# Performance work log

Measured on AMD Instinct MI355X. Metric: run time of the kernel, lower is better.

## Reference

```python
"""Two-layer hybrid bidirectional encoder trunk with parallel head groups (Hymba-style).

Each layer: x <- x + RMSNorm_post( W_out . concat[ attn_group, conv_group, sgu_group ] ),
where all groups read RMSNorm_pre(x) through ONE combined input projection whose columns are
partitioned among the groups, and each group output is multiplied by its own SiLU gate path
(Mamba-style widening) before the shared output projection.
  attn_group : GQA (8 q heads / 2 kv heads, head_dim 64), per-head RMS-normalised q/k,
               2-D axial rotary (row = t // GRID_W on dims 0..31, column = t % GRID_W on dims 32..63),
               bidirectional softmax, swept in 128-query blocks.
  conv_group : Conformer convolution module: GLU -> centred depthwise conv (width 31) ->
               LayerNorm over channels -> swish (its final pointwise projection = its rows of W_out).
  sgu_group  : chunked gMLP spatial gating unit: u * (W_s LN(v) + b) with a full (bidirectional)
               128x128 position-mixing matrix per head inside each 128-token chunk.
Inputs:  x (BATCH, SEQ, D_MODEL) float32 and per-layer parameters stacked on a leading DEPTH axis.
Output:  (BATCH, SEQ, D_MODEL).
"""
import jax, jax.numpy as jnp
from jax import lax

D_MODEL = 1024
BATCH = 2
SEQ = 16384
DEPTH = 2

HEAD_DIM = 64
GRID_W = 64
EPS = 1e-6

ATT_HEADS = 8
ATT_KV_HEADS = 2
ATT_WIDTH = ATT_HEADS * HEAD_DIM
KV_WIDTH = ATT_KV_HEADS * HEAD_DIM
Q_BLOCK = 128
ROPE_THETA = 10000.0
ROPE_AXIS_DIM = HEAD_DIM // 2

CONV_GROUPS = 4
CONV_WIDTH = CONV_GROUPS * HEAD_DIM
CONV_KERNEL = 31

SG_HEADS = 4
SG_WIDTH = SG_HEADS * HEAD_DIM
SG_CHUNK = 128

D_MIX = ATT_WIDTH + CONV_WIDTH + SG_WIDTH

IN_SPLIT_SIZES = (
    ATT_WIDTH,
    KV_WIDTH,
    KV_WIDTH,
    ATT_WIDTH,
    2 * CONV_WIDTH,
    CONV_WIDTH,
    SG_WIDTH,
    SG_WIDTH,
    SG_WIDTH,
)
D_IN = sum(IN_SPLIT_SIZES)


def _split_points():
    pts, acc = [], 0
    for s in IN_SPLIT_SIZES[:-1]:
        acc += s
        pts.append(acc)
    return pts


def rms_norm(x, g):
    xf = x.astype(jnp.float32)
    y = xf * lax.rsqrt(jnp.mean(xf * xf, axis=-1, keepdims=True) + EPS) * g.astype(jnp.float32)
    return y.astype(x.dtype)


def layer_norm(x, g, b):
    xf = x.astype(jnp.float32)
    mu = jnp.mean(xf, axis=-1, keepdims=True)
    xc = xf - mu
    var = jnp.mean(xc * xc, axis=-1, keepdims=True)
    y = xc * lax.rsqrt(var + EPS) * g.astype(jnp.float32) + b.astype(jnp.float32)
    return y.astype(x.dtype)


def rope_1d(x, pos):
    d = x.shape[-1]
    half = d // 2
    inv_freq = ROPE_THETA ** (-jnp.arange(half, dtype=jnp.float32) / half)
    ang = pos[:, None] * inv_freq[None, :]
    cos = jnp.cos(ang)[:, None, :]
    sin = jnp.sin(ang)[:, None, :]
    xf = x.astype(jnp.float32)
    x1, x2 = xf[..., :half], xf[..., half:]
    out = jnp.concatenate([x1 * cos - x2 * sin, x2 * cos + x1 * sin], axis=-1)
    return out.astype(x.dtype)


def axial_rope(x, row, col):
    return jnp.concatenate([rope_1d(x[..., :ROPE_AXIS_DIM], row),
                            rope_1d(x[..., ROPE_AXIS_DIM:], col)], axis=-1)


def attention_group(q, k, v):
    B, S = q.shape[0], q.shape[1]
    G = ATT_HEADS // ATT_KV_HEADS
    nblk = S // Q_BLOCK
    qb = q.reshape(B, nblk, Q_BLOCK, ATT_KV_HEADS, G, HEAD_DIM).transpose(1, 0, 3, 4, 2, 5)
    kt = k.transpose(0, 2, 1, 3)
    vt = v.transpose(0, 2, 1, 3)
    scale = HEAD_DIM ** -0.5

    def one_block(qi):
        s = jnp.einsum('bkgqd,bksd->bkgqs', qi, kt, preferred_element_type=jnp.float32) * scale
        p = jax.nn.softmax(s, axis=-1)
        return jnp.einsum('bkgqs,bksd->bkgqd', p.astype(vt.dtype), vt)

    o = lax.map(one_block, qb)
    return o.transpose(1, 0, 4, 2, 3, 5).reshape(B, S, ATT_WIDTH)


def conv_group(a, dw_w, dw_b, ln_g, ln_b):
    h = a[..., :CONV_WIDTH] * jax.nn.sigmoid(a[..., CONV_WIDTH:])
    pad = CONV_KERNEL // 2
    h = lax.conv_general_dilated(
        h, dw_w[:, None, :].astype(h.dtype), window_strides=(1,), padding=[(pad, pad)],
        dimension_numbers=('NWC', 'WIO', 'NWC'), feature_group_count=CONV_WIDTH) + dw_b
    h = layer_norm(h, ln_g, ln_b)
    return jax.nn.silu(h)


def spatial_gating_group(u, v, ln_g, ln_b, w_s, b_s):
    B, S = u.shape[0], u.shape[1]
    u = jax.nn.gelu(u, approximate=False)
    v = layer_norm(jax.nn.gelu(v, approximate=False), ln_g, ln_b)
    n = S // SG_CHUNK
    vc = v.reshape(B, n, SG_CHUNK, SG_HEADS, HEAD_DIM)
    mixed = jnp.einsum('hpq,bnqhd->bnphd', w_s, vc) + b_s.T[None, None, :, :, None]
    return u * mixed.reshape(B, S, SG_WIDTH)


def setup_inputs(seed: int = 0) -> dict:
    key = jax.random.key(seed)
    ks = jax.random.split(key, 16)
    f32 = jnp.float32
    x = jax.random.normal(ks[0], (BATCH, SEQ, D_MODEL), f32)
    pre_norm = 1.0 + 0.05 * jax.random.normal(ks[1], (DEPTH, D_MODEL), f32)
    post_norm = 1.0 + 0.05 * jax.random.normal(ks[2], (DEPTH, D_MODEL), f32)
    w_in = jax.random.normal(ks[3], (DEPTH, D_MODEL, D_IN), f32) * D_MODEL ** -0.5
    w_out = jax.random.normal(ks[4], (DEPTH, D_MIX, D_MODEL), f32) * D_MIX ** -0.5
    q_norm = 1.0 + 0.05 * jax.random.normal(ks[5], (DEPTH, HEAD_DIM), f32)
    k_norm = 1.0 + 0.05 * jax.random.normal(ks[6], (DEPTH, HEAD_DIM), f32)
    conv_dw = jax.random.normal(ks[7], (DEPTH, CONV_KERNEL, CONV_WIDTH), f32) * CONV_KERNEL ** -0.5
    conv_dw_b = 0.02 * jax.random.normal(ks[8], (DEPTH, CONV_WIDTH), f32)
    conv_ln_g = 1.0 + 0.05 * jax.random.normal(ks[9], (DEPTH, CONV_WIDTH), f32)
    conv_ln_b = 0.02 * jax.random.normal(ks[10], (DEPTH, CONV_WIDTH), f32)
    sg_ln_g = 1.0 + 0.05 * jax.random.normal(ks[11], (DEPTH, SG_WIDTH), f32)
    sg_ln_b = 0.02 * jax.random.normal(ks[12], (DEPTH, SG_WIDTH), f32)
    sg_w = jax.random.normal(ks[13], (DEPTH, SG_HEADS, SG_CHUNK, SG_CHUNK), f32) * SG_CHUNK ** -0.5
    sg_b = 1.0 + 0.1 * jax.random.normal(ks[14], (DEPTH, SG_HEADS, SG_CHUNK), f32)
    return {"x": x, "pre_norm": pre_norm, "post_norm": post_norm, "w_in": w_in, "w_out": w_out,
            "q_norm": q_norm, "k_norm": k_norm, "conv_dw": conv_dw, "conv_dw_b": conv_dw_b,
            "conv_ln_g": conv_ln_g, "conv_ln_b": conv_ln_b, "sg_ln_g": sg_ln_g, "sg_ln_b": sg_ln_b,
            "sg_w": sg_w, "sg_b": sg_b}


def reference(x, pre_norm, post_norm, w_in, w_out, q_norm, k_norm, conv_dw, conv_dw_b,
              conv_ln_g, conv_ln_b, sg_ln_g, sg_ln_b, sg_w, sg_b):
    B, S = x.shape[0], x.shape[1]
    rows = S // GRID_W
    row = jnp.repeat(jnp.arange(rows, dtype=jnp.int32), GRID_W).astype(jnp.float32)
    col = jnp.tile(jnp.arange(GRID_W, dtype=jnp.int32), rows).astype(jnp.float32)
    split_pts = _split_points()

    for l in range(DEPTH):
        h = rms_norm(x, pre_norm[l])
        proj = jnp.einsum('bsd,de->bse', h, w_in[l])
        q, k, v, g_att, a_conv, g_conv, u_sg, v_sg, g_sg = jnp.split(proj, split_pts, axis=-1)

        q = axial_rope(rms_norm(q.reshape(B, S, ATT_HEADS, HEAD_DIM), q_norm[l]), row, col)
        k = axial_rope(rms_norm(k.reshape(B, S, ATT_KV_HEADS, HEAD_DIM), k_norm[l]), row, col)
        v = v.reshape(B, S, ATT_KV_HEADS, HEAD_DIM)
        att = attention_group(q, k, v) * jax.nn.silu(g_att)

        cnv = conv_group(a_conv, conv_dw[l], conv_dw_b[l], conv_ln_g[l], conv_ln_b[l]) * jax.nn.silu(g_conv)

        sgu = spatial_gating_group(u_sg, v_sg, sg_ln_g[l], sg_ln_b[l], sg_w[l], sg_b[l]) * jax.nn.silu(g_sg)

        mix = jnp.einsum('bse,ed->bsd', jnp.concatenate([att, cnv, sgu], axis=-1), w_out[l])
        x = x + rms_norm(mix, post_norm[l])
    return x
```

## Files before the change

kernel.hip:

```cpp
#include <hip/hip_runtime.h>
#include <hip/hip_cooperative_groups.h>
#include <cstdio>
#include <cstdint>
namespace cg = cooperative_groups;
#include <hip/hip_bf16.h>
#include <cmath>
namespace pg8 {
#define PG8_LAS __attribute__((address_space(3)))
typedef unsigned short bf16_t;
typedef short bf16x8 __attribute__((ext_vector_type(8)));
typedef float f32x4 __attribute__((ext_vector_type(4)));
typedef unsigned u32x4 __attribute__((ext_vector_type(4)));
constexpr int BM = 256, BK = 64, HALF = 128, HTB = HALF * BK * 2  , STAGE_BYTES = 8 * HTB, NXCD = 8, WGM = 8;

__host__ __device__ __forceinline__ int lds_byte(int r, int c) { const int st = (r >> 4) * 2 + (c >> 5), rr = r & 15, cc = c & 31, ob = rr * 64 + cc * 2; return st * 1024 + (ob ^ (((ob >> 9) & 1) << 5)); }
__host__ __device__ __forceinline__ void stage_rc(int b, int& R, int& C) { const int st = b / 1024, sb = b % 1024, swz = sb ^ (((sb >> 9) & 1) << 5); R = (st >> 1) * 16 + swz / 64; C = (st & 1) * 32 + (swz % 64) / 2; }
__host__ __device__ __forceinline__ int perm32(int rho) { const int n = rho >> 4, i = rho & 15; return 8 * (i >> 2) + 4 * n + (i & 3); }

struct Unit { int pm, pn; };
struct Gemm { const bf16_t* A; const bf16_t* Bt; int M, N, K; };

struct StaticOrder {
    int nM, nN, nwg, G, c;
    __host__ __device__ void init(int M, int N, int G_, int c_) { nM = M / BM; nN = N / BM; nwg = nM * nN; G = G_; c = c_; }
    __host__ __device__ bool next(int i, Unit& u) const {
        const long L = (long)i * G + c; if (L >= nwg) return false;
        int wgid = (int)L; { const int q = nwg / NXCD, r = nwg % NXCD, xcd = wgid % NXCD, off = wgid / NXCD; wgid = (xcd < r ? xcd * (q + 1) : r * (q + 1) + (xcd - r) * q) + off; }
        const int nig = WGM * nN, gid = wgid / nig, fm = gid * WGM, gsz = (nM - fm) < WGM ? (nM - fm) : WGM;
        u.pm = fm + ((wgid % nig) % gsz); u.pn = (wgid % nig) / gsz; return true;
    }
    __device__ __forceinline__ void a_ready(const Unit&) const {}
    __device__ __forceinline__ void done(const Unit&) const {}
};

__device__ __forceinline__ unsigned cvt_pk_bf16(float lo, float hi) { unsigned r; asm volatile("v_cvt_pk_bf16_f32 %0, %1, %2" : "=v"(r) : "v"(lo), "v"(hi)); return r; }
typedef float f32x2 __attribute__((ext_vector_type(2)));
__device__ __forceinline__ f32x2 gelu_pk(f32x2 v) {
    const f32x2 av = __builtin_elementwise_abs(v), d = av * 0.2316418882f + 1.0f;
    f32x2 t; t.x = __builtin_amdgcn_rcpf(d.x); t.y = __builtin_amdgcn_rcpf(d.y);
    f32x2 q = t * 0.5307027145f + (-0.7265760135f); q = q * t + 0.7107068705f; q = q * t + (-0.142248368f); q = q * t + 0.127414796f; q = q * t;
    const f32x2 s = (v * v) * (-0.72134752044f);
    f32x2 e; e.x = __builtin_amdgcn_exp2f(s.x); e.y = __builtin_amdgcn_exp2f(s.y);
    const f32x2 m = v * (q * e), r = v - m;
// ... 21 lines not shown
                    if (ACT == 1) { f32x2 a = gelu_pk((f32x2){v0[0], v0[1]}), b = gelu_pk((f32x2){v0[2], v0[3]}), c = gelu_pk((f32x2){v1[0], v1[1]}), d = gelu_pk((f32x2){v1[2], v1[3]});
                        v0 = (f32x4){a.x, a.y, b.x, b.y}; v1 = (f32x4){c.x, c.y, d.x, d.y}; }
                    v0 = v0 * sc; v1 = v1 * sc; u32x4 w; w.x = cvt_pk_bf16(v0[0], v0[1]); w.y = cvt_pk_bf16(v0[2], v0[3]); w.z = cvt_pk_bf16(v1[0], v1[1]); w.w = cvt_pk_bf16(v1[2], v1[3]);
                    *(u32x4*)(rowp + bj * HALF) = w; } }
    }
};
struct EpiProj {
    static constexpr bool PERM = true, AFTER_DRAIN = false;
    bf16_t* Q; bf16_t* KV; bf16_t* R;
    __device__ __forceinline__ void operator()(const f32x4 (&acc)[2][2][4][2], const Unit& u, int wr, int wc, int fr, int fq) const {
        bf16_t* base; int ldc, colt;
        if (u.pn < 2) { base = Q; ldc = 512; colt = u.pn * 256; } else if (u.pn == 2) { base = KV; ldc = 256; colt = 0; } else { base = R; ldc = 2048; colt = (u.pn - 3) * 256; }
        const int row0 = u.pm * BM + wr * 64 + fr; const int col0 = colt + wc * 32 + 8 * fq;
#pragma unroll
        for (int ai = 0; ai < 2; ++ai)
#pragma unroll
            for (int m = 0; m < 4; ++m) { bf16_t* rowp = base + (size_t)(row0 + ai * HALF + m * 16) * ldc + col0;
#pragma unroll
                for (int bj = 0; bj < 2; ++bj) { const f32x4 v0 = acc[ai][bj][m][0], v1 = acc[ai][bj][m][1];
                    u32x4 w; w.x = cvt_pk_bf16(v0[0], v0[1]); w.y = cvt_pk_bf16(v0[2], v0[3]); w.z = cvt_pk_bf16(v1[0], v1[1]); w.w = cvt_pk_bf16(v1[2], v1[3]);
                    *(u32x4*)(rowp + bj * HALF) = w; } }
    }
};
template <class Epi, class Sched, bool ALIGN_EPI = false, bool SP2 = false>
__device__ __forceinline__ void gemm_phase(PG8_LAS unsigned char* lds, const Gemm g, const Sched& S, const Epi& E) {
    int tid_l = threadIdx.x; asm volatile("" : "+v"(tid_l));
    const int tid = tid_l, wid = __builtin_amdgcn_readfirstlane(tid >> 6), lane = tid & 63, wr = wid >> 2, wc = wid & 3, fr = lane & 15, fq = lane >> 4;
    const int K = g.K, nt = K / BK;
    unsigned voffA[2], voffB[2];
#pragma unroll
    for (int i = 0; i < 2; ++i) { int R, C; stage_rc(tid * 16 + i * 8192, R, C); const int Rb = Epi::PERM ? ((R & ~31) + perm32(R & 31)) : R;
        voffA[i] = (unsigned)(R * K + C) * 2u; voffB[i] = (unsigned)(Rb * K + C) * 2u; }
    const size_t kstep = (size_t)(BK * 2);
    const size_t hstep = (size_t)HALF * K * 2;
    const size_t tstep = 2 * hstep;
    const unsigned ldsw = (unsigned)wid * 1024u;
    const int aoff = lds_byte(wr * 64 + fr, fq * 8), boff = lds_byte(wc * 32 + fr, fq * 8);
#define PG8_SA(b, h) (((b) * 2 + (h)) * HTB)
#define PG8_SB(b, h) ((4 + (b) * 2 + (h)) * HTB)
#define PG8_STAGE(bufoff, gbase, voff) do { _Pragma("unroll") for (int _i = 0; _i < 2; ++_i) \
        __builtin_amdgcn_global_load_lds((const unsigned*)((const char*)(gbase) + (voff)[_i]), (PG8_LAS unsigned*)(lds + (bufoff) + ldsw + _i * 8192), 16, 0, 0); } while (0)
#define PG8_LDA(dst, b, h) do { _Pragma("unroll") for (int m = 0; m < 4; ++m) _Pragma("unroll") for (int k = 0; k < 2; ++k) dst[m][k] = *(const PG8_LAS bf16x8*)(lds + PG8_SA(b, h) + aoff + m * 2048 + k * 1024); } while (0)
#define PG8_LDB(dst, b, h) do { _Pragma("unroll") for (int n = 0; n < 2; ++n) _Pragma("unroll") for (int k = 0; k < 2; ++k) dst[n][k] = *(const PG8_LAS bf16x8*)(lds + PG8_SB(b, h) + boff + n * 2048 + k * 1024); } while (0)
#define PG8_MMA(ai, bj, At, Bt) do { __builtin_amdgcn_s_setprio(1); _Pragma("unroll") for (int m = 0; m < 4; ++m) _Pragma("unroll") for (int n = 0; n < 2; ++n) _Pragma("unroll") for (int k = 0; k < 2; ++k) \
        acc[ai][bj][m][n] = __builtin_amdgcn_mfma_f32_16x16x32_bf16(Bt[n][k], At[m][k], acc[ai][bj][m][n], 0, 0, 0); __builtin_amdgcn_s_setprio(0); } while (0)
#define PG8_WAIT_V(n) asm volatile("s_waitcnt vmcnt(" #n ")" ::: "memory")
#define PG8_WAIT_L(n) asm volatile("s_waitcnt lgkmcnt(" #n ")" ::: "memory")
#define PG8_BAR __builtin_amdgcn_s_barrier()
#define PG8_SCHED __builtin_amdgcn_sched_barrier(0)
    Unit cur, nxt; int ui = 0;
    if (!S.next(0, cur)) return;
    f32x4 acc[2][2][4][2];
#pragma unroll
    for (int a = 0; a < 2; ++a)
#pragma unroll
        for (int b = 0; b < 2; ++b)
#pragma unroll
// ... 181 lines not shown
  #define DMA_V(t,slot) glds16(vsrc+(long)(t)*KVBLK*KP,(unsigned)__builtin_amdgcn_readfirstlane(vdst+(slot)))
  const int vb0=(int)(lds0+LDS_V)+((lane>>4)&1)*32+(lane&3)*8+(4*hi+((lane&15)>>2))*64;
  const char*Kbase=shm+LDS_K; bf16x8 kf[8];
  const lds_cptr shm3=(lds_cptr)shm; const lds_cptr kp0=shm3+LDS_K+hi*1024+r32*16; const lds_cptr vp0=shm3+LDS_V+((lane>>4)&1)*32+(lane&3)*8+(4*hi+((lane&15)>>2))*64;
  const int NT=SEQ/KVBLK;
  DMA_K(0,0);DMA_V(0,0);DMA_K(1,SLOTB);
  bf16x8 qr[4];
  #pragma unroll
  for(int d0=0;d0<4;++d0)qr[d0]=*reinterpret_cast<const bf16x8*>(&Qw[(long)r32*QP+d0*16+hi*8]);
  float l_reg=0.f;f32x16 o[2];o[0]=f32x16{};o[1]=f32x16{};f32x16 negm;
  _Pragma("unroll") for(int r=0;r<16;++r)negm[r]=-cshift;
  asm volatile("":"+v"(negm));
  const int qrel=wid*QBLK+r32;
  #define CMASK(P0,P1,t) do{}while(0)
  bool resc=false;
  #define START(P0,P1) do{ const float rm=rowmax(P0,P1); resc=false; \
    { const float dl=rm; mhat=fadd_s(mhat,dl); \
      _Pragma("unroll") for(int r=0;r<16;++r){P0[r]=fsub_s(P0[r],dl);P1[r]=fsub_s(P1[r],dl);} \
      _Pragma("unroll") for(int r=0;r<16;++r)negm[r]=-mhat; asm volatile("":"+v"(negm)); } \
    _Pragma("unroll") for(int r=0;r<16;++r)P0[r]=__builtin_amdgcn_exp2f(P0[r]); }while(0)
  #define RESC() do{ if(resc){ asm volatile("s_waitcnt lgkmcnt(0)":::"memory"); \
      _Pragma("unroll") for(int d_=0;d_<2;++d_) _Pragma("unroll") for(int r=0;r<16;++r)o[d_][r]*=wsf[crow(r,hi)]; } }while(0)
  f32x16 pA0,pA1,pB0,pB1;
  __builtin_amdgcn_s_setprio(1);
  int sl_prev=0,sl_cur=0,sl_next=SLOTB;
  #define ROT() do{sl_prev=sl_cur;sl_cur=sl_next;sl_next=(sl_next==(NSLOT-1)*SLOTB)?0:sl_next+SLOTB;}while(0)
  DMA_K(2,2*SLOTB);
  WAIT_BAR(3);
  qkt(pA0,pA1,Kbase,qr,negm,r32,hi);asm volatile("s_nop 15\n\ts_nop 7":"+v"(pA0),"+v"(pA1));CMASK(pA0,pA1,0);
  _Pragma("unroll") for(int r=0;r<16;++r)pA0[r]=__builtin_amdgcn_exp2f(pA0[r]);
  _Pragma("unroll") for(int r=0;r<16;++r)pA1[r]=__builtin_amdgcn_exp2f(pA1[r]);
  WAIT_BAR(0);
  DMA_K(3,0);DMA_V(1,SLOTB);
  ROT();
  kload8(kf,kp0+sl_cur);
  WAIT_BAR(2);
  s16x4 vlo[8],vhi[8]; u32x4 pw0,pw1,pw2,pw3;
  #define PKW(P,B) cvtpk_s(P[B],P[B+1])
  #define PAF(k) __builtin_bit_cast(bf16x8,pw##k)
  #define VFR(i) (bf16x8){vlo[i][0],vlo[i][1],vlo[i][2],vlo[i][3],vhi[i][0],vhi[i][1],vhi[i][2],vhi[i][3]}
  #define PIN(x) asm volatile("":"+v"(x))
  #define MX3(a,b,c) __builtin_fmaxf(__builtin_fmaxf((a),(b)),(c))
  #define GAPA(MF,A0,A1,A2,A3,W0,W1,PW) do{ __builtin_amdgcn_s_setprio(2); MF; __builtin_amdgcn_s_setprio(1); sacc+=A0; sacc+=A1; sacc+=A2; sacc+=A3; PIN(sacc); W0; W1; PIN(PW); SBAR(); }while(0)
  #define EX(v) __builtin_amdgcn_exp2f(v)
  #define GAPB(MF,X,B) do{ __builtin_amdgcn_s_setprio(0); MF; __builtin_amdgcn_s_setprio(1); X[B]=EX(X[B]); X[B+1]=EX(X[B+1]); X[B+2]=EX(X[B+2]); X[B+3]=EX(X[B+3]); PIN(X); SBAR(); }while(0)
  #define VRD(i) do{ vlo[i]=vtr(vp_+(((i)>>2)*4096+((i)&3)*1024)); vhi[i]=vtr(vp_+(((i)>>2)*4096+((i)&3)*1024+512)); }while(0)
  #define KRD(G,j) do{ if(G){ kload2(kf,kp0+sl_next,j); SBAR(); } }while(0)
  #define STEP(C0,C1,P0,P1,t,GK,GV,GL) do{ SBAR(); \
    const lds_cptr vp_=vp0+sl_prev; \
    VRD(0); SBAR(); float sacc=(P0[0]+P0[1]); \
    GAPA(C0=__builtin_amdgcn_mfma_f32_32x32x16_bf16(kf[0],qr[0],negm,0,0,0), P0[2],P0[3],P0[4],P0[5],     pw0[0]=PKW(P0,0), pw0[1]=PKW(P0,2), pw0); \
    VRD(4); SBAR(); GAPA(C1=__builtin_amdgcn_mfma_f32_32x32x16_bf16(kf[1],qr[0],negm,0,0,0), P0[6],P0[7],P0[8],P0[9],     pw0[2]=PKW(P0,4), pw0[3]=PKW(P0,6), pw0); \
    VRD(1); SBAR(); GAPA(C0=__builtin_amdgcn_mfma_f32_32x32x16_bf16(kf[2],qr[1],C0,0,0,0),   P0[10],P0[11],P0[12],P0[13], pw1[0]=PKW(P0,8), pw1[1]=PKW(P0,10), pw1); \
    VRD(5); SBAR(); GAPA(C1=__builtin_amdgcn_mfma_f32_32x32x16_bf16(kf[3],qr[1],C1,0,0,0),   P0[14],P0[15],P1[0],P1[1],   pw1[2]=PKW(P0,12),pw1[3]=PKW(P0,14), pw1); \
    VRD(2); SBAR(); GAPA(C0=__builtin_amdgcn_mfma_f32_32x32x16_bf16(kf[4],qr[2],C0,0,0,0),   P1[2],P1[3],P1[4],P1[5],     pw2[0]=PKW(P1,0), pw2[1]=PKW(P1,2), pw2); \
    VRD(6); SBAR(); GAPA(C1=__builtin_amdgcn_mfma_f32_32x32x16_bf16(kf[5],qr[2],C1,0,0,0),   P1[6],P1[7],P1[8],P1[9],     pw2[2]=PKW(P1,4), pw2[3]=PKW(P1,6), pw2); \
    VRD(3); SBAR(); GAPA(C0=__builtin_amdgcn_mfma_f32_32x32x16_bf16(kf[6],qr[3],C0,0,0,0),   P1[10],P1[11],P1[12],P1[13], pw3[0]=PKW(P1,8), pw3[1]=PKW(P1,10), pw3); \
    VRD(7); SBAR(); GAPA(C1=__builtin_amdgcn_mfma_f32_32x32x16_bf16(kf[7],qr[3],C1,0,0,0),   P1[14],P1[15],0.f,0.f,       pw3[2]=PKW(P1,12),pw3[3]=PKW(P1,14), pw3); \
    l_reg+=sacc; \
    if(GK){DMA_K((t)+3,sl_cur);} if(GV){DMA_V((t)+1,sl_next);} \
    SBAR(); \
    GAPB(o[0]=__builtin_amdgcn_mfma_f32_32x32x16_bf16(PAF(0),VFR(0),o[0],0,0,0), C0,0); \
    GAPB(o[1]=__builtin_amdgcn_mfma_f32_32x32x16_bf16(PAF(0),VFR(4),o[1],0,0,0), C0,4); \
    KRD(GL,0); GAPB(o[0]=__builtin_amdgcn_mfma_f32_32x32x16_bf16(PAF(1),VFR(1),o[0],0,0,0), C0,8); \
    KRD(GL,1); GAPB(o[1]=__builtin_amdgcn_mfma_f32_32x32x16_bf16(PAF(1),VFR(5),o[1],0,0,0), C0,12); \
    KRD(GL,2); GAPB(o[0]=__builtin_amdgcn_mfma_f32_32x32x16_bf16(PAF(2),VFR(2),o[0],0,0,0), C1,0); \
    KRD(GL,3); GAPB(o[1]=__builtin_amdgcn_mfma_f32_32x32x16_bf16(PAF(2),VFR(6),o[1],0,0,0), C1,4); \
    GAPB(o[0]=__builtin_amdgcn_mfma_f32_32x32x16_bf16(PAF(3),VFR(3),o[0],0,0,0), C1,8); \
// ... 26 lines not shown
  #undef GAPB
  #undef EX
  #undef VRD
  #undef KRD
  #undef STEP
  #undef ENDW
  {auto rr=__builtin_amdgcn_permlane32_swap(__float_as_uint(l_reg),__float_as_uint(l_reg),false,false);l_reg=__uint_as_float(rr[0])+__uint_as_float(rr[1]);}
  if(hi==0)wsf[32+r32]=l_reg;asm volatile("s_waitcnt lgkmcnt(0)":::"memory");
  float rli[16];
  #pragma unroll
  for(int r=0;r<16;++r)rli[r]=__builtin_amdgcn_rcpf(wsf[32+crow(r,hi)]);
  bf16*Ow=O+(rowbase+q0+wid*QBLK)*OP+h*D; const bf16*Gw=G+(rowbase+q0+wid*QBLK)*GP+h*D;
  { bf16*stg=(bf16*)(shm+LDS_OST)+wid*2048;
    #pragma unroll
    for(int r=0;r<16;++r){const int orow=crow(r,hi);
      #pragma unroll
      for(int d0=0;d0<2;++d0)stg[orow*64+d0*32+r32]=__float2bfloat16(o[d0][r]*rli[r]);}
    asm volatile("s_waitcnt lgkmcnt(0)":::"memory");
    #pragma unroll
    for(int i=0;i<4;++i){const int row=i*8+(lane>>3),ch=lane&7; u32x4 v=*(const u32x4*)(stg+row*64+ch*8); const u32x4 g=*(const u32x4*)(Gw+(long)row*GP+ch*8);
      _Pragma("unroll") for(int j=0;j<4;++j){ const float o0=__uint_as_float(v[j]<<16),o1=__uint_as_float(v[j]&0xffff0000u),g0=__uint_as_float(g[j]<<16),g1=__uint_as_float(g[j]&0xffff0000u);
        const float s0=g0*__builtin_amdgcn_rcpf(1.f+__builtin_amdgcn_exp2f(-1.4426950408889634f*g0)),s1=g1*__builtin_amdgcn_rcpf(1.f+__builtin_amdgcn_exp2f(-1.4426950408889634f*g1)); v[j]=cvtpk_s(o0*s0,o1*s1);}
      ATTN_STORE16(Ow+(long)row*OP+ch*8,v);} }
  __builtin_amdgcn_s_setprio(0);
  asm volatile("s_waitcnt lgkmcnt(0)\n\ts_barrier":::"memory");
  #undef DMA_K
  #undef DMA_V
  #undef CMASK
  #undef START
  #undef RESC
  #undef ROT
}
constexpr int ATTN_LDS_BYTES=LDS_BYTES;
struct AttnTensors { const bf16* Q; const bf16* K; const bf16* V; bf16* O; const bf16* G; float cshift; };
struct AttnUnit { int bh; int qb; };
struct StaticOrder {
  int vcu,G;
  __device__ __forceinline__ explicit StaticOrder(int grid,int block):vcu((grid%8==0)?(block%8)*(grid/8)+block/8:block),G(grid){}
  __device__ __forceinline__ bool next(int i,AttnUnit&u)const{ const int NU=BATCH*NHEAD*NQB; const int per=(NU+G-1)/G; if(i>=per)return false; const int id=vcu*per+i; if(id>=NU)return false; u.bh=id/NQB; u.qb=id%NQB; return true; }
  __device__ __forceinline__ void a_ready(const AttnUnit&)const{}
  __device__ __forceinline__ void done(const AttnUnit&)const{}
};
template<class Sched,int THRL=8> __device__ __forceinline__ void attn_phase(char*lds,const AttnTensors&T,const Sched&S){
  AttnUnit u;
  for(int i=0;S.next(i,u);++i){ S.a_ready(u); attn_unit<THRL>(u.bh/NHEAD,u.bh%NHEAD,u.qb,T.Q,T.K,T.V,T.O,T.G,T.cshift,lds); S.done(u); }
}
#undef SBAR
#undef WAIT_BAR
}
#ifndef MK_SPLIT
#define MK_SPLIT 0
#endif
constexpr int NWAVES = 8;
constexpr int BATCH = 2, SEQ = 16384, DMODEL = 1024, M = BATCH * SEQ, DIN = 2816, DEPTH = 2;
constexpr float EPS = 1e-6f;
constexpr int NPHASE = 1 + 5 * DEPTH;
constexpr size_t MiB = 1u << 20;
constexpr size_t WS_TAB = 0;
constexpr size_t WS_CTL = 512 * 1024, CTL_ZERO_BYTES = 16384;
constexpr size_t WS_WIN = 1 * MiB;
constexpr size_t WS_WOUT = 12 * MiB;
constexpr size_t WS_XN = 16 * MiB;
constexpr size_t WS_Q = 80 * MiB;
constexpr size_t WS_KV = 112 * MiB;
constexpr size_t WS_R = 128 * MiB;
constexpr size_t WS_MO = 256 * MiB;
constexpr size_t WS_END = 320 * MiB;
constexpr int LDS_BYTES = 147456;
constexpr int MISC_OFF = 131072 + 320;

#define LAS __attribute__((address_space(3)))
typedef unsigned short bf16;
typedef unsigned u32x4 __attribute__((ext_vector_type(4)));
typedef unsigned u32x2 __attribute__((ext_vector_type(2)));
typedef float f32x4 __attribute__((ext_vector_type(4)));
typedef float f32x2 __attribute__((ext_vector_type(2)));
typedef float f32x16 __attribute__((ext_vector_type(16)));
typedef short bf16x8 __attribute__((ext_vector_type(8)));

__device__ __forceinline__ float bflo(unsigned v) { return __uint_as_float(v << 16); }
__device__ __forceinline__ float bfhi(unsigned v) { return __uint_as_float(v & 0xffff0000u); }
__device__ __forceinline__ float bf1(unsigned short v) { return __uint_as_float(((unsigned)v) << 16); }
__device__ __forceinline__ unsigned pk2(float lo, float hi) { return pg8::cvt_pk_bf16(lo, hi); }
__device__ __forceinline__ float sigmoid_(float x) { return __builtin_amdgcn_rcpf(1.f + __builtin_amdgcn_exp2f(-1.4426950408889634f * x)); }
__device__ __forceinline__ float silu_(float x) { return x * sigmoid_(x); }
__device__ __forceinline__ float gelu_(float v) {
    const float av = __builtin_fabsf(v), t = __builtin_amdgcn_rcpf(av * 0.2316418882f + 1.0f);
    float q = t * 0.5307027145f + (-0.7265760135f); q = q * t + 0.7107068705f; q = q * t + (-0.142248368f); q = q * t + 0.127414796f; q = q * t;
    const float e = __builtin_amdgcn_exp2f((v * v) * (-0.72134752044f));
    const float m = v * (q * e);
// ... 36 lines not shown
            if (mode >= 1) {
                f32x4 y[4]; float ss = 0.f;
#pragma unroll
                for (int j = 0; j < 4; ++j) { const u32x2 w = yw[k][j]; y[j] = (f32x4){bflo(w.x), bfhi(w.x), bflo(w.y), bfhi(w.y)};
                    ss += (y[j].x * y[j].x + y[j].y * y[j].y) + (y[j].z * y[j].z + y[j].w * y[j].w); }
                const float r = 1.0f / sqrtf(wave_sum(ss) * (1.f / DMODEL) + EPS);
#pragma unroll
                for (int j = 0; j < 4; ++j) { const f32x4 g = *(const f32x4*)(gpost + 4 * lane + 256 * j); x[k][j] = x[k][j] + y[j] * r * g;
                    __builtin_nontemporal_store(x[k][j], (f32x4*)(xout + m * DMODEL + 4 * lane + 256 * j)); }
            }
            if (mode <= 1) {
                float ss = 0.f;
#pragma unroll
                for (int j = 0; j < 4; ++j) ss += (x[k][j].x * x[k][j].x + x[k][j].y * x[k][j].y) + (x[k][j].z * x[k][j].z + x[k][j].w * x[k][j].w);
                const float r = 1.0f / sqrtf(wave_sum(ss) * (1.f / DMODEL) + EPS);
#pragma unroll
                for (int j = 0; j < 4; ++j) { const f32x4 g = *(const f32x4*)(gpre + 4 * lane + 256 * j); const f32x4 v = x[k][j] * r * g;
                    u32x2 w; w.x = pk2(v.x, v.y); w.y = pk2(v.z, v.w); *(u32x2*)(xn + m * DMODEL + 4 * lane + 256 * j) = w; }
            }
        }
    }
}

struct ChunkParams { bf16* Q; bf16* KV; const bf16* R; bf16* MIX; const f32x2* tab; const float *q_norm, *k_norm, *conv_dw, *conv_dw_b, *conv_ln_g, *conv_ln_b, *sg_ln_g, *sg_ln_b, *sg_w, *sg_b; };
__device__ __forceinline__ void chunk_phase(LAS unsigned char* lds, const ChunkParams& P, int vcu, int G, int tid_in) {
    int tid = tid_in; asm volatile("" : "+v"(tid));
    int lane = tid & 63, wave = __builtin_amdgcn_readfirstlane(tid >> 6);
#define RELAUNDER() do { asm volatile("" : "+v"(tid)); lane = tid & 63; wave = __builtin_amdgcn_readfirstlane(tid >> 6); } while (0)
    for (int ch = vcu; ch < M / 128; ch += G) {
        RELAUNDER();
        const int row0 = ch * 128, t0 = (ch % (SEQ / 128)) * 128;
        LAS unsigned short* glu = (LAS unsigned short*)lds;
        LAS float* wl = (LAS float*)(lds + 81920);
        LAS f32x2* tabl = (LAS f32x2*)(lds + 116736);
        {
            f32x2 tv[3]; f32x4 wv[4];
#pragma unroll
            for (int k = 0; k < 3; ++k) { const int it = tid + 512 * k; const int e = it >> 4, i = it & 15; const int pos = e < 2 ? (t0 >> 6) + e : e - 2; tv[k] = (it < 66 * 16) ? P.tab[pos * 16 + i] : (f32x2){0.f, 0.f}; }
#pragma unroll
            for (int k = 0; k < 4; ++k) { const int it = tid + 512 * k; wv[k] = (it < 31 * 64) ? ((const f32x4*)P.conv_dw)[it] : (f32x4){0.f, 0.f, 0.f, 0.f}; }
#pragma unroll
            for (int k = 0; k < 3; ++k) { const int it = tid + 512 * k; if (it < 66 * 16) tabl[it] = tv[k]; }
#pragma unroll
            for (int k = 0; k < 4; ++k) { const int it = tid + 512 * k; if (it < 31 * 64) ((LAS f32x4*)wl)[it] = wv[k]; }
        }
        __syncthreads();
        RELAUNDER();
// ... 122 lines not shown
            for (int kk = 0; kk < 8; ++kk) {
                bf16x8 a[2], b[2];
#pragma unroll
                for (int pi = 0; pi < 2; ++pi) { const float* wp = Wh + (size_t)(64 * ph + 32 * pi + r32) * 128 + 16 * kk + 8 * hi; const f32x4 x0 = *(const f32x4*)wp, x1 = *(const f32x4*)(wp + 4);
                    u32x4 pk; pk.x = pk2(x0.x, x0.y); pk.y = pk2(x0.z, x0.w); pk.z = pk2(x1.x, x1.y); pk.w = pk2(x1.z, x1.w); a[pi] = __builtin_bit_cast(bf16x8, pk); }
#pragma unroll
                for (int di = 0; di < 2; ++di) b[di] = *(const LAS bf16x8*)(vT + (64 * hd + 32 * di + r32) * 136 + 16 * kk + 8 * hi);
#pragma unroll
                for (int pi = 0; pi < 2; ++pi)
#pragma unroll
                    for (int di = 0; di < 2; ++di) acc[pi][di] = __builtin_amdgcn_mfma_f32_32x32x16_bf16(a[pi], b[di], acc[pi][di], 0, 0, 0);
            }
            __syncthreads();
            LAS float* stg = (LAS float*)(lds + wave * 16384);
#pragma unroll
            for (int pi = 0; pi < 2; ++pi)
#pragma unroll
                for (int r = 0; r < 16; ++r) { const int pl = 32 * pi + crow_(r, hi); const float bs = P.sg_b[hd * 128 + 64 * ph + pl];
#pragma unroll
                    for (int di = 0; di < 2; ++di) stg[pl * 64 + 32 * di + r32] = acc[pi][di][r] + bs; }
            asm volatile("s_waitcnt lgkmcnt(0)" ::: "memory");
#pragma unroll 1
            for (int ib = 0; ib < 8; ib += 4) {
                const int d0 = (lane & 7) * 8; u32x4 uu[4], gg[4];
#pragma unroll
                for (int k = 0; k < 4; ++k) { const size_t row = (size_t)(row0 + 64 * ph + (ib + k) * 8 + (lane >> 3));
                    uu[k] = *(const u32x4*)(P.R + row * 2048 + 1280 + 64 * hd + d0); gg[k] = *(const u32x4*)(P.R + row * 2048 + 1792 + 64 * hd + d0); }
#pragma unroll
                for (int k = 0; k < 4; ++k) { const int pl = (ib + k) * 8 + (lane >> 3); const size_t row = (size_t)(row0 + 64 * ph + pl);
                    const f32x4 m0 = *(const LAS f32x4*)(stg + pl * 64 + d0), m1 = *(const LAS f32x4*)(stg + pl * 64 + d0 + 4);
                    u32x4 o;
                    o[0] = pk2(gelu_(bflo(uu[k][0])) * m0[0] * silu_(bflo(gg[k][0])), gelu_(bfhi(uu[k][0])) * m0[1] * silu_(bfhi(gg[k][0])));
                    o[1] = pk2(gelu_(bflo(uu[k][1])) * m0[2] * silu_(bflo(gg[k][1])), gelu_(bfhi(uu[k][1])) * m0[3] * silu_(bfhi(gg[k][1])));
                    o[2] = pk2(gelu_(bflo(uu[k][2])) * m1[0] * silu_(bflo(gg[k][2])), gelu_(bfhi(uu[k][2])) * m1[1] * silu_(bfhi(gg[k][2])));
                    o[3] = pk2(gelu_(bflo(uu[k][3])) * m1[2] * silu_(bflo(gg[k][3])), gelu_(bfhi(uu[k][3])) * m1[3] * silu_(bfhi(gg[k][3])));
                    *(u32x4*)(P.MIX + row * 1024 + 768 + 64 * hd + d0) = o;
                    asm volatile("" ::: "memory"); }
            }
        }
        __syncthreads();
    }
}

#define XB_TMO      128
#define XB_XCNT(j)  (256  + 64 * (j))
#define XB_XSUB(j)  (1280 + 64 * (j))
#define XB_XGEN(j)  (2304 + 64 * (j))
#define XB_TOP      3328
#define XB_TOPGEN   3392
#define XCD_BAR_WORDS 3456
#define XB_SPIN_CAP (1u << 18)

__device__ __forceinline__ unsigned xb_ld(unsigned* p)              { return __hip_atomic_load(p, __ATOMIC_RELAXED, __HIP_MEMORY_SCOPE_AGENT); }
__device__ __forceinline__ unsigned xb_add(unsigned* p, unsigned v) { return __hip_atomic_fetch_add(p, v, __ATOMIC_RELAXED, __HIP_MEMORY_SCOPE_AGENT); }
__device__ __forceinline__ unsigned xb_xcc_id() { return (unsigned)__builtin_amdgcn_s_getreg((3 << 11) | 20) & 0xFu; }
#define XB_SPIN(cond, bar) do { unsigned _sp = 0; while (cond) { __builtin_amdgcn_s_sleep(1); \
    if ((++_sp & 255u) == 0u) { if (xb_ld(&(bar)[XB_TMO])) break; if (_sp > XB_SPIN_CAP) { atomicAdd(&(bar)[XB_TMO], 1u); break; } } } } while (0)

// ... 76 lines not shown
#if MK_SPLIT
#define SEAM(k) do { } while (0)
#else
#define SEAM(k) do { if (IN(k) && IN((k) + 1)) { xcd_barrier(bar); } } while (0)
#endif
    if (IN(0)) {
        LAS float* scr = (LAS float*)(L + wave * 16384);
        constexpr int I_IN = (DMODEL / 64) * (DIN / 32), I_OUT = (DMODEL / 64) * (DMODEL / 32), I_L = I_IN + I_OUT;
        for (int it = gw; it < DEPTH * I_L; it += NGW) { const int l = it / I_L, r = it - l * I_L;
            if (r < I_IN) p0_transpose_item(w_in + (size_t)l * DMODEL * DIN, DMODEL, DIN, WIN_T + (size_t)l * DIN * DMODEL, scr, r, lane);
            else p0_transpose_item(w_out + (size_t)l * DMODEL * DMODEL, DMODEL, DMODEL, WOUT_T + (size_t)l * DMODEL * DMODEL, scr, r - I_IN, lane); }
        for (int idx = bx * (NWAVES * 64) + tid; idx < 256 * 16; idx += G * NWAVES * 64) { const int pos = idx >> 4, i = idx & 15;
            const float inv = exp2f(-(float)i * (13.287712379549449f / 16.0f));
            const float ang = (float)pos * inv;
            double rev = (double)ang * 0.15915494309189535; rev -= __builtin_rint(rev);
            tab[idx] = (f32x2){__builtin_amdgcn_cosf((float)rev), __builtin_amdgcn_sinf((float)rev)}; }
        norm_phase(0, x, nullptr, nullptr, pre_norm, nullptr, XN, gw, NGW, lane);
    }
    SEAM(0);
#pragma unroll 1
    for (int l = 0; l < DEPTH; ++l) {
        const int pb = 1 + 5 * l;
        if (IN(pb)) {
            pg8::Gemm g{XN, WIN_T + (size_t)l * DIN * DMODEL, M, DIN, DMODEL}; pg8::StaticOrder S; S.init(M, DIN, G, bx);
            pg8::EpiProj E{Qb, KVb, Rb};
            pg8::gemm_phase<pg8::EpiProj, pg8::StaticOrder, PG8_ALIGN, PG8_SP2>(L, g, S, E);
#if defined(DUP_GEMM)
            if (l == 0) { __syncthreads(); pg8::gemm_phase<pg8::EpiProj, pg8::StaticOrder, PG8_ALIGN, PG8_SP2>(L, g, S, E); }
#endif
        }
        SEAM(pb);
        if (IN(pb + 1)) {
            ChunkParams P{Qb, KVb, Rb, MIX, tab, args.in[5] + l * 64, args.in[6] + l * 64, args.in[7] + (size_t)l * 31 * 256, args.in[8] + l * 256, args.in[9] + l * 256, args.in[10] + l * 256,
                          args.in[11] + l * 256, args.in[12] + l * 256, args.in[13] + (size_t)l * 4 * 128 * 128, args.in[14] + l * 4 * 128};
            chunk_phase(L, P, vcu, G, tid);
#if defined(DUP_CHUNK)
            if (l == 1) { ChunkParams P2 = P; P2.Q = (bf16*)(ws + WS_MO); P2.KV = (bf16*)(ws + WS_MO + 40 * MiB); chunk_phase(L, P2, vcu, G, tid); }
#endif
        }
        SEAM(pb + 1);
        if (IN(pb + 2)) {
            float gq = __builtin_fabsf(args.in[5][l * 64 + lane]), gk = __builtin_fabsf(args.in[6][l * 64 + lane]);
#pragma unroll
            for (int o = 1; o < 64; o <<= 1) { gq = __builtin_fmaxf(gq, __shfl_xor(gq, o)); gk = __builtin_fmaxf(gk, __shfl_xor(gk, o)); }
            const float cshift = __builtin_fmaxf(0.f, 8.0f * 1.4426950408889634f * gq * gk - 24.0f);
            const attn_body::AttnTensors AT{(const attn_body::bf16*)Qb, (const attn_body::bf16*)KVb, (const attn_body::bf16*)(KVb + 128), (attn_body::bf16*)MIX, (const attn_body::bf16*)Rb, cshift};
            const attn_body::StaticOrder S(G, bx);
            attn_body::attn_phase<attn_body::StaticOrder>((char*)lds, AT, S);
#if defined(DUP_ATTN)
            if (l == 0) { __syncthreads(); attn_body::attn_phase<attn_body::StaticOrder>((char*)lds, AT, S); }
#endif
        }
        SEAM(pb + 2);
        if (IN(pb + 3)) {
            pg8::Gemm g{MIX, WOUT_T + (size_t)l * DMODEL * DMODEL, M, DMODEL, DMODEL}; pg8::StaticOrder S; S.init(M, DMODEL, G, bx);
            pg8::EpiBf16<0> E{MO, DMODEL, nullptr, 0, 0, 1.f};
// ... 4 lines not shown
            if (l + 1 < DEPTH) norm_phase(1, l == 0 ? x : out, MO, post_norm + l * DMODEL, pre_norm + (l + 1) * DMODEL, out, XN, gw, NGW, lane);
#if defined(DUP_NORM)
            if (l == 0) norm_phase(1, x, MO, post_norm, pre_norm + DMODEL, out, XN, gw, NGW, lane);
#endif
            else norm_phase(2, l == 0 ? x : out, MO, post_norm + l * DMODEL, nullptr, out, nullptr, gw, NGW, lane);
        }
        if (l + 1 < DEPTH) SEAM(pb + 4);
    }
#undef IN
#undef SEAM
}

extern "C" void kernel_launch(void* const* d_in, const int* in_sizes, int n_in, void* d_out, int out_size, void* d_ws, size_t ws_size, hipStream_t stream) {
    static int grid = 0;
    if (grid == 0) {
        if (n_in != 15 || in_sizes[0] != M * DMODEL || out_size != M * DMODEL || ws_size < WS_END) { fprintf(stderr, "kernel_launch: unexpected problem shape / workspace (%d inputs, ws %zu)\n", n_in, ws_size); grid = -1; return; }
        int dev = 0, cus = 0, per_cu = 0;
        if (hipGetDevice(&dev) != hipSuccess || hipDeviceGetAttribute(&cus, hipDeviceAttributeMultiprocessorCount, dev) != hipSuccess) { grid = -1; return; }
        if (hipFuncSetAttribute((const void*)mega_fwd, hipFuncAttributeMaxDynamicSharedMemorySize, LDS_BYTES) != hipSuccess) { fprintf(stderr, "kernel_launch: hipFuncSetAttribute failed\n"); grid = -1; return; }
        if (hipOccupancyMaxActiveBlocksPerMultiprocessor(&per_cu, (const void*)mega_fwd, NWAVES * 64, LDS_BYTES) != hipSuccess || per_cu < 1) { fprintf(stderr, "kernel_launch: occupancy query gave %d\n", per_cu); per_cu = 1; }
        (void)hipGetLastError();
        grid = cus * per_cu;
        if (M % (NR * grid * NWAVES) != 0) { grid = 256; }
        if (grid > cus * per_cu || M % (NR * grid * NWAVES) != 0) { fprintf(stderr, "kernel_launch: unsupported device geometry (%d CUs x %d)\n", cus, per_cu); grid = -1; return; }
    }
    if (grid < 0) return;
    Args a{};
    for (int i = 0; i < 15; ++i) a.in[i] = (const float*)d_in[i];
    a.out = (float*)d_out; a.ws = (unsigned char*)d_ws;
    void* kargs[] = {&a};
#if MK_SPLIT
    for (int ph = 0; ph < NPHASE; ++ph) { a.ph_lo = ph; a.ph_hi = ph + 1;
        hipError_t e = hipLaunchCooperativeKernel((const void*)mega_fwd, dim3(grid), dim3(NWAVES * 64), kargs, LDS_BYTES, stream);
        if (e != hipSuccess) { fprintf(stderr, "kernel_launch: launch %d failed: %s\n", ph, hipGetErrorString(e)); break; } }
#else
    a.ph_lo = 0; a.ph_hi = NPHASE;
    hipError_t e = hipLaunchCooperativeKernel((const void*)mega_fwd, dim3(grid), dim3(NWAVES * 64), kargs, LDS_BYTES, stream);
    if (e != hipSuccess) fprintf(stderr, "kernel_launch: cooperative launch failed: %s (grid %d)\n", hipGetErrorString(e), grid);
#endif
}
```

Baseline: 2.941 ms.

## Split last projection tile column by K across CUs to balance GEMM tail

The input projection GEMM now covers all but its last 256 output columns (the SGU gate). Those columns are computed as a split-K pair per row tile: each of 256 CUs handles one row tile and one half of K, writing bf16 partial sums into a new workspace region, and the SGU epilogue adds the two partials before SiLU. This aims to remove wave-quantisation tail imbalance in the projection phase, at the cost of extra workspace traffic and bf16 rounding of the partials. The attention kernel's wave-priority settings are also lowered, and the launch now requires exactly 256 workgroups.

New measurement: 2.918 ms (median of 2 runs). No clear change (-0.8%).

```diff
diff --git a/kernel.hip b/kernel.hip
--- a/kernel.hip
+++ b/kernel.hip
@@ -18,7 +18,7 @@
 __host__ __device__ __forceinline__ int perm32(int rho) { const int n = rho >> 4, i = rho & 15; return 8 * (i >> 2) + 4 * n + (i & 3); }
 
 struct Unit { int pm, pn; };
-struct Gemm { const bf16_t* A; const bf16_t* Bt; int M, N, K; };
+struct Gemm { const bf16_t* A; const bf16_t* Bt; int M, N, K; int ld = 0; };
 
 struct StaticOrder {
     int nM, nN, nwg, G, c;
@@ -86,17 +86,24 @@
                     *(u32x4*)(rowp + bj * HALF) = w; } }
     }
 };
+
+struct OneUnit {
+    Unit u;
+    __host__ __device__ bool next(int i, Unit& o) const { if (i) return false; o = u; return true; }
+    __device__ __forceinline__ void a_ready(const Unit&) const {}
+    __device__ __forceinline__ void done(const Unit&) const {}
+};
 template <class Epi, class Sched, bool ALIGN_EPI = false, bool SP2 = false>
 __device__ __forceinline__ void gemm_phase(PG8_LAS unsigned char* lds, const Gemm g, const Sched& S, const Epi& E) {
     int tid_l = threadIdx.x; asm volatile("" : "+v"(tid_l));
     const int tid = tid_l, wid = __builtin_amdgcn_readfirstlane(tid >> 6), lane = tid & 63, wr = wid >> 2, wc = wid & 3, fr = lane & 15, fq = lane >> 4;
-    const int K = g.K, nt = K / BK;
+    const int K = g.K, LD = g.ld ? g.ld : g.K, nt = K / BK;
     unsigned voffA[2], voffB[2];
 #pragma unroll
     for (int i = 0; i < 2; ++i) { int R, C; stage_rc(tid * 16 + i * 8192, R, C); const int Rb = Epi::PERM ? ((R & ~31) + perm32(R & 31)) : R;
-        voffA[i] = (unsigned)(R * K + C) * 2u; voffB[i] = (unsigned)(Rb * K + C) * 2u; }
+        voffA[i] = (unsigned)(R * LD + C) * 2u; voffB[i] = (unsigned)(Rb * LD + C) * 2u; }
     const size_t kstep = (size_t)(BK * 2);
-    const size_t hstep = (size_t)HALF * K * 2;
+    const size_t hstep = (size_t)HALF * LD * 2;
     const size_t tstep = 2 * hstep;
     const unsigned ldsw = (unsigned)wid * 1024u;
     const int aoff = lds_byte(wr * 64 + fr, fq * 8), boff = lds_byte(wc * 32 + fr, fq * 8);
@@ -324,7 +331,6 @@
   #define RESC() do{ if(resc){ asm volatile("s_waitcnt lgkmcnt(0)":::"memory"); \
       _Pragma("unroll") for(int d_=0;d_<2;++d_) _Pragma("unroll") for(int r=0;r<16;++r)o[d_][r]*=wsf[crow(r,hi)]; } }while(0)
   f32x16 pA0,pA1,pB0,pB1;
-  __builtin_amdgcn_s_setprio(1);
   int sl_prev=0,sl_cur=0,sl_next=SLOTB;
   #define ROT() do{sl_prev=sl_cur;sl_cur=sl_next;sl_next=(sl_next==(NSLOT-1)*SLOTB)?0:sl_next+SLOTB;}while(0)
   DMA_K(2,2*SLOTB);
@@ -343,9 +349,9 @@
   #define VFR(i) (bf16x8){vlo[i][0],vlo[i][1],vlo[i][2],vlo[i][3],vhi[i][0],vhi[i][1],vhi[i][2],vhi[i][3]}
   #define PIN(x) asm volatile("":"+v"(x))
   #define MX3(a,b,c) __builtin_fmaxf(__builtin_fmaxf((a),(b)),(c))
-  #define GAPA(MF,A0,A1,A2,A3,W0,W1,PW) do{ __builtin_amdgcn_s_setprio(2); MF; __builtin_amdgcn_s_setprio(1); sacc+=A0; sacc+=A1; sacc+=A2; sacc+=A3; PIN(sacc); W0; W1; PIN(PW); SBAR(); }while(0)
+  #define GAPA(MF,A0,A1,A2,A3,W0,W1,PW) do{ __builtin_amdgcn_s_setprio(1); MF; __builtin_amdgcn_s_setprio(0); sacc+=A0; sacc+=A1; sacc+=A2; sacc+=A3; PIN(sacc); W0; W1; PIN(PW); SBAR(); }while(0)
   #define EX(v) __builtin_amdgcn_exp2f(v)
-  #define GAPB(MF,X,B) do{ __builtin_amdgcn_s_setprio(0); MF; __builtin_amdgcn_s_setprio(1); X[B]=EX(X[B]); X[B+1]=EX(X[B+1]); X[B+2]=EX(X[B+2]); X[B+3]=EX(X[B+3]); PIN(X); SBAR(); }while(0)
+  #define GAPB(MF,X,B) do{ MF; X[B]=EX(X[B]); X[B+1]=EX(X[B+1]); X[B+2]=EX(X[B+2]); X[B+3]=EX(X[B+3]); PIN(X); SBAR(); }while(0)
   #define VRD(i) do{ vlo[i]=vtr(vp_+(((i)>>2)*4096+((i)&3)*1024)); vhi[i]=vtr(vp_+(((i)>>2)*4096+((i)&3)*1024+512)); }while(0)
   #define KRD(G,j) do{ if(G){ kload2(kf,kp0+sl_next,j); SBAR(); } }while(0)
   #define STEP(C0,C1,P0,P1,t,GK,GV,GL) do{ SBAR(); \
@@ -418,7 +424,6 @@
       _Pragma("unroll") for(int j=0;j<4;++j){ const float o0=__uint_as_float(v[j]<<16),o1=__uint_as_float(v[j]&0xffff0000u),g0=__uint_as_float(g[j]<<16),g1=__uint_as_float(g[j]&0xffff0000u);
         const float s0=g0*__builtin_amdgcn_rcpf(1.f+__builtin_amdgcn_exp2f(-1.4426950408889634f*g0)),s1=g1*__builtin_amdgcn_rcpf(1.f+__builtin_amdgcn_exp2f(-1.4426950408889634f*g1)); v[j]=cvtpk_s(o0*s0,o1*s1);}
       ATTN_STORE16(Ow+(long)row*OP+ch*8,v);} }
-  __builtin_amdgcn_s_setprio(0);
   asm volatile("s_waitcnt lgkmcnt(0)\n\ts_barrier":::"memory");
   #undef DMA_K
   #undef DMA_V
@@ -461,7 +466,8 @@
 constexpr size_t WS_KV = 112 * MiB;
 constexpr size_t WS_R = 128 * MiB;
 constexpr size_t WS_MO = 256 * MiB;
-constexpr size_t WS_END = 320 * MiB;
+constexpr size_t WS_GS = 320 * MiB;
+constexpr size_t WS_END = 352 * MiB;
 constexpr int LDS_BYTES = 147456;
 constexpr int MISC_OFF = 131072 + 320;
 
@@ -544,7 +550,7 @@
     }
 }
 
-struct ChunkParams { bf16* Q; bf16* KV; const bf16* R; bf16* MIX; const f32x2* tab; const float *q_norm, *k_norm, *conv_dw, *conv_dw_b, *conv_ln_g, *conv_ln_b, *sg_ln_g, *sg_ln_b, *sg_w, *sg_b; };
+struct ChunkParams { bf16* Q; bf16* KV; const bf16* GS; const bf16* R; bf16* MIX; const f32x2* tab; const float *q_norm, *k_norm, *conv_dw, *conv_dw_b, *conv_ln_g, *conv_ln_b, *sg_ln_g, *sg_ln_b, *sg_w, *sg_b; };
 __device__ __forceinline__ void chunk_phase(LAS unsigned char* lds, const ChunkParams& P, int vcu, int G, int tid_in) {
     int tid = tid_in; asm volatile("" : "+v"(tid));
     int lane = tid & 63, wave = __builtin_amdgcn_readfirstlane(tid >> 6);
@@ -713,18 +719,18 @@
             asm volatile("s_waitcnt lgkmcnt(0)" ::: "memory");
 #pragma unroll 1
             for (int ib = 0; ib < 8; ib += 4) {
-                const int d0 = (lane & 7) * 8; u32x4 uu[4], gg[4];
+                const int d0 = (lane & 7) * 8; u32x4 uu[4], gg[4], gh[4];
 #pragma unroll
                 for (int k = 0; k < 4; ++k) { const size_t row = (size_t)(row0 + 64 * ph + (ib + k) * 8 + (lane >> 3));
-                    uu[k] = *(const u32x4*)(P.R + row * 2048 + 1280 + 64 * hd + d0); gg[k] = *(const u32x4*)(P.R + row * 2048 + 1792 + 64 * hd + d0); }
+                    uu[k] = *(const u32x4*)(P.R + row * 2048 + 1280 + 64 * hd + d0); gg[k] = *(const u32x4*)(P.GS + row * 256 + 64 * hd + d0); gh[k] = *(const u32x4*)(P.GS + (size_t)M * 256 + row * 256 + 64 * hd + d0); }
 #pragma unroll
                 for (int k = 0; k < 4; ++k) { const int pl = (ib + k) * 8 + (lane >> 3); const size_t row = (size_t)(row0 + 64 * ph + pl);
                     const f32x4 m0 = *(const LAS f32x4*)(stg + pl * 64 + d0), m1 = *(const LAS f32x4*)(stg + pl * 64 + d0 + 4);
                     u32x4 o;
-                    o[0] = pk2(gelu_(bflo(uu[k][0])) * m0[0] * silu_(bflo(gg[k][0])), gelu_(bfhi(uu[k][0])) * m0[1] * silu_(bfhi(gg[k][0])));
-                    o[1] = pk2(gelu_(bflo(uu[k][1])) * m0[2] * silu_(bflo(gg[k][1])), gelu_(bfhi(uu[k][1])) * m0[3] * silu_(bfhi(gg[k][1])));
-                    o[2] = pk2(gelu_(bflo(uu[k][2])) * m1[0] * silu_(bflo(gg[k][2])), gelu_(bfhi(uu[k][2])) * m1[1] * silu_(bfhi(gg[k][2])));
-                    o[3] = pk2(gelu_(bflo(uu[k][3])) * m1[2] * silu_(bflo(gg[k][3])), gelu_(bfhi(uu[k][3])) * m1[3] * silu_(bfhi(gg[k][3])));
+                    o[0] = pk2(gelu_(bflo(uu[k][0])) * m0[0] * silu_(bflo(gg[k][0]) + bflo(gh[k][0])), gelu_(bfhi(uu[k][0])) * m0[1] * silu_(bfhi(gg[k][0]) + bfhi(gh[k][0])));
+                    o[1] = pk2(gelu_(bflo(uu[k][1])) * m0[2] * silu_(bflo(gg[k][1]) + bflo(gh[k][1])), gelu_(bfhi(uu[k][1])) * m0[3] * silu_(bfhi(gg[k][1]) + bfhi(gh[k][1])));
+                    o[2] = pk2(gelu_(bflo(uu[k][2])) * m1[0] * silu_(bflo(gg[k][2]) + bflo(gh[k][2])), gelu_(bfhi(uu[k][2])) * m1[1] * silu_(bfhi(gg[k][2]) + bfhi(gh[k][2])));
+                    o[3] = pk2(gelu_(bflo(uu[k][3])) * m1[2] * silu_(bflo(gg[k][3]) + bflo(gh[k][3])), gelu_(bfhi(uu[k][3])) * m1[3] * silu_(bfhi(gg[k][3]) + bfhi(gh[k][3])));
                     *(u32x4*)(P.MIX + row * 1024 + 768 + 64 * hd + d0) = o;
                     asm volatile("" ::: "memory"); }
             }
@@ -847,16 +853,23 @@
     for (int l = 0; l < DEPTH; ++l) {
         const int pb = 1 + 5 * l;
         if (IN(pb)) {
-            pg8::Gemm g{XN, WIN_T + (size_t)l * DIN * DMODEL, M, DIN, DMODEL}; pg8::StaticOrder S; S.init(M, DIN, G, bx);
+            pg8::Gemm g{XN, WIN_T + (size_t)l * DIN * DMODEL, M, DIN - 256, DMODEL}; pg8::StaticOrder S; S.init(M, DIN - 256, G, bx);
             pg8::EpiProj E{Qb, KVb, Rb};
             pg8::gemm_phase<pg8::EpiProj, pg8::StaticOrder, PG8_ALIGN, PG8_SP2>(L, g, S, E);
+            {
+                const int pm2 = vcu >> 1, kh = vcu & 1;
+                pg8::Gemm g2{XN + kh * 512, WIN_T + (size_t)l * DIN * DMODEL + (size_t)(DIN - 256) * DMODEL + kh * 512, M, 256, 512, DMODEL};
+                pg8::OneUnit S2{pg8::Unit{pm2, 0}};
+                pg8::EpiBf16<0> E2{(bf16*)(ws + WS_GS) + (size_t)kh * M * 256, 256, nullptr, 0, 0, 1.f};
+                pg8::gemm_phase<pg8::EpiBf16<0>, pg8::OneUnit, false, PG8_SP2>(L, g2, S2, E2);
+            }
 #if defined(DUP_GEMM)
             if (l == 0) { __syncthreads(); pg8::gemm_phase<pg8::EpiProj, pg8::StaticOrder, PG8_ALIGN, PG8_SP2>(L, g, S, E); }
 #endif
         }
         SEAM(pb);
         if (IN(pb + 1)) {
-            ChunkParams P{Qb, KVb, Rb, MIX, tab, args.in[5] + l * 64, args.in[6] + l * 64, args.in[7] + (size_t)l * 31 * 256, args.in[8] + l * 256, args.in[9] + l * 256, args.in[10] + l * 256,
+            ChunkParams P{Qb, KVb, (const bf16*)(ws + WS_GS), Rb, MIX, tab, args.in[5] + l * 64, args.in[6] + l * 64, args.in[7] + (size_t)l * 31 * 256, args.in[8] + l * 256, args.in[9] + l * 256, args.in[10] + l * 256,
                           args.in[11] + l * 256, args.in[12] + l * 256, args.in[13] + (size_t)l * 4 * 128 * 128, args.in[14] + l * 4 * 128};
             chunk_phase(L, P, vcu, G, tid);
 #if defined(DUP_CHUNK)
@@ -907,7 +920,7 @@
         (void)hipGetLastError();
         grid = cus * per_cu;
         if (M % (NR * grid * NWAVES) != 0) { grid = 256; }
-        if (grid > cus * per_cu || M % (NR * grid * NWAVES) != 0) { fprintf(stderr, "kernel_launch: unsupported device geometry (%d CUs x %d)\n", cus, per_cu); grid = -1; return; }
+        if (grid != 256 || grid > cus * per_cu || M % (NR * grid * NWAVES) != 0) { fprintf(stderr, "kernel_launch: unsupported device geometry (%d CUs x %d)\n", cus, per_cu); grid = -1; return; }
     }
     if (grid < 0) return;
     Args a{};
```
